# Optimization experiments

Hardware: AMD Instinct MI355X
Metric: run time of the kernel (lower is better)

Reference implementation:

```python
import math
import jax, jax.numpy as jnp
from jax import lax
import numpy as np

D_MODEL = 1024
BATCH = 1
SEQ = 16384
DEPTH = 1
DEC_BATCH = 16
DEC_SEQ = 16
PAST_LEN = 2048

CHUNK = 64
Q_BLOCK = 128
HEAD_DIM = 64
N_DIFF_HEADS = 4
N_FOX_HEADS = 8
A_WIDTH = N_DIFF_HEADS * 2 * HEAD_DIM
B_WIDTH = N_FOX_HEADS * HEAD_DIM
D_FF = ((8 * D_MODEL // 3 + 255) // 256) * 256
NUM_BUCKETS = 32
MAX_DISTANCE = 128
ALPHA = (2 * DEPTH) ** 0.25
BETA = (8 * DEPTH) ** -0.25
FORGET_BIAS = 3.0
LN_EPS = 1e-5
NEG = -1e30
IN_COLS = 3 * A_WIDTH + 3 * B_WIDTH + N_FOX_HEADS + 2 * D_MODEL
SPLITS = [int(v) for v in np.cumsum([A_WIDTH] * 3 + [B_WIDTH] * 3 + [N_FOX_HEADS])]


def layer_norm(x, g, b):
    x32 = x.astype(jnp.float32)
    mu = jnp.mean(x32, axis=-1, keepdims=True)
    var = jnp.mean(jnp.square(x32 - mu), axis=-1, keepdims=True)
    return ((x32 - mu) * lax.rsqrt(var + LN_EPS) * g + b).astype(x.dtype)


def modulation(c, w, b):
    m = jax.nn.silu(c) @ w + b
    return [t[:, None, :] for t in jnp.split(m, 6, axis=-1)]


def t5_bucket(rel):
    nb = NUM_BUCKETS // 2
    ret = jnp.where(rel > 0, nb, 0)
    n = jnp.abs(rel)
    max_exact = nb // 2
    nf = jnp.maximum(n, 1).astype(jnp.float32)
    large = max_exact + (jnp.log(nf / max_exact) / math.log(MAX_DISTANCE / max_exact)
                         * (nb - max_exact)).astype(jnp.int32)
    large = jnp.minimum(large, nb - 1)
    return ret + jnp.where(n < max_exact, n, large)


def mixer_inputs(h, w_in_l, b_forget_l):
    B, T, _ = h.shape
    z = h @ w_in_l
    qa, ka, va, qb, kb, vb, f_logit, gates = jnp.split(z, SPLITS, axis=-1)
    heads_a = lambda a: a.reshape(B, T, N_DIFF_HEADS, 2 * HEAD_DIM)
    heads_b = lambda a: a.reshape(B, T, N_FOX_HEADS, HEAD_DIM)
    logf = jax.nn.log_sigmoid((f_logit + b_forget_l).astype(jnp.float32))
    ga, gb = jnp.split(gates, 2, axis=-1)
    return (heads_a(qa), heads_a(ka), heads_a(va), heads_b(qb), heads_b(kb), heads_b(vb), logf, ga, gb)


def diff_attention(qa, ka, va, q_pos, k_pos, rel_bias, lam):
    mask = (k_pos[None, :] // CHUNK) <= (q_pos[:, None] // CHUNK)
    bias = jnp.transpose(rel_bias[t5_bucket(k_pos[None, :] - q_pos[:, None])], (2, 0, 1)).astype(jnp.float32)
    scale = HEAD_DIM ** -0.5

    def probs(q, k):
        s = jnp.einsum('bqhd,bkhd->bhqk', q, k).astype(jnp.float32) * scale + bias
        return jax.nn.softmax(jnp.where(mask, s, NEG), axis=-1)

    p = probs(qa[..., :HEAD_DIM], ka[..., :HEAD_DIM]) - lam * probs(qa[..., HEAD_DIM:], ka[..., HEAD_DIM:])
    return jnp.einsum('bhqk,bkhe->bqhe', p.astype(va.dtype), va)


def fox_attention(q, k, v, fq, fk, q_pos, k_pos):
    mask = k_pos[None, :] <= q_pos[:, None]
    decay = jnp.transpose(fq, (0, 2, 1))[..., :, None] - jnp.transpose(fk, (0, 2, 1))[..., None, :]
    s = jnp.einsum('bqhd,bkhd->bhqk', q, k).astype(jnp.float32) * (HEAD_DIM ** -0.5) + decay
    p = jax.nn.softmax(jnp.where(mask, s, NEG), axis=-1)
    return jnp.einsum('bhqk,bkhd->bqhd', p.astype(v.dtype), v)


def prompt_attention(qa, ka, va, qb, kb, vb, F, rel_bias, lam):
    B, S = qa.shape[:2]
    k_pos = jnp.arange(S, dtype=jnp.int32)

    def block(i):
        start = i * Q_BLOCK
        sl = lambda a: lax.dynamic_slice_in_dim(a, start, Q_BLOCK, axis=1)
        q_pos = start + jnp.arange(Q_BLOCK, dtype=jnp.int32)
        oa = diff_attention(sl(qa), ka, va, q_pos, k_pos, rel_bias, lam)
        ob = fox_attention(sl(qb), kb, vb, sl(F), F, q_pos, k_pos)
        return oa, ob

    oa, ob = lax.map(block, jnp.arange(S // Q_BLOCK, dtype=jnp.int32))
    unblock = lambda o: jnp.moveaxis(o, 0, 1).reshape(B, S, o.shape[3], o.shape[4])
    return unblock(oa), unblock(ob)


def mixer_output(oa, ob, ga, gb, subln_g_l, w_a, w_b, w_o_l, lam_init):
    B, T = oa.shape[:2]
    oa32 = oa.astype(jnp.float32)
    oa = (oa32 * lax.rsqrt(jnp.mean(jnp.square(oa32), axis=-1, keepdims=True) + LN_EPS)
          * subln_g_l * (1.0 - lam_init)).astype(ob.dtype)
    pa = oa.reshape(B, T, A_WIDTH) @ w_a
    pb = ob.reshape(B, T, B_WIDTH) @ w_b
    return (jax.nn.sigmoid(ga) * pa + jax.nn.sigmoid(gb) * pb) @ w_o_l


def post_mixer(x, y_mix, mod, ln1_g_l, ln1_b_l, ln2_g_l, ln2_b_l, w_ffn_in_l, w_ffn_out_l):
    _, _, gate1, shift2, scale2, gate2 = mod
    x1 = layer_norm(ALPHA * x + gate1 * y_mix, ln1_g_l, ln1_b_l)
    h2 = x1 * (1 + scale2) + shift2
    g, u = jnp.split(h2 @ w_ffn_in_l, 2, axis=-1)
    f = (jax.nn.silu(g) * u) @ w_ffn_out_l
    return layer_norm(ALPHA * x1 + gate2 * f, ln2_g_l, ln2_b_l)


def setup_inputs(seed: int = 0) -> dict:
    key = jax.random.key(seed)
    ks = jax.random.split(key, 32)
    nrm = lambda k, shape, s=1.0: jax.random.normal(k, shape, jnp.float32) * s
    col_scale = jnp.concatenate([
        jnp.ones((2 * A_WIDTH,), jnp.float32), jnp.full((A_WIDTH,), BETA, jnp.float32),
        jnp.ones((2 * B_WIDTH,), jnp.float32), jnp.full((B_WIDTH,), BETA, jnp.float32),
        jnp.ones((N_FOX_HEADS + 2 * D_MODEL,), jnp.float32)])
    return {
        'x_prompt': nrm(ks[0], (BATCH, SEQ, D_MODEL)),
        'x_sample': nrm(ks[1], (DEC_BATCH, DEC_SEQ, D_MODEL)),
        'cache_diff_k': nrm(ks[2], (DEPTH, DEC_BATCH, PAST_LEN, N_DIFF_HEADS, 2 * HEAD_DIM)),
        'cache_diff_v': nrm(ks[3], (DEPTH, DEC_BATCH, PAST_LEN, N_DIFF_HEADS, 2 * HEAD_DIM), BETA),
        'cache_fox_k': nrm(ks[4], (DEPTH, DEC_BATCH, PAST_LEN, N_FOX_HEADS, HEAD_DIM)),
        'cache_fox_v': nrm(ks[5], (DEPTH, DEC_BATCH, PAST_LEN, N_FOX_HEADS, HEAD_DIM), BETA),
        'cache_fox_logf': jax.nn.log_sigmoid(FORGET_BIAS + nrm(ks[6], (DEPTH, DEC_BATCH, PAST_LEN, N_FOX_HEADS))),
        'c_prompt': nrm(ks[7], (BATCH, D_MODEL)),
        'c_sample': nrm(ks[8], (DEC_BATCH, D_MODEL)),
        'w_ada': nrm(ks[9], (DEPTH, D_MODEL, 6 * D_MODEL), D_MODEL ** -0.5),
        'b_ada': nrm(ks[10], (DEPTH, 6 * D_MODEL), 0.02),
        'w_in': nrm(ks[11], (DEPTH, D_MODEL, IN_COLS), D_MODEL ** -0.5) * col_scale,
        'b_forget': FORGET_BIAS + nrm(ks[12], (DEPTH, N_FOX_HEADS), 0.1),
        'lambda_q1': nrm(ks[13], (DEPTH, HEAD_DIM), 0.1),
        'lambda_k1': nrm(ks[14], (DEPTH, HEAD_DIM), 0.1),
        'lambda_q2': nrm(ks[15], (DEPTH, HEAD_DIM), 0.1),
        'lambda_k2': nrm(ks[16], (DEPTH, HEAD_DIM), 0.1),
        'subln_g': 1.0 + nrm(ks[17], (DEPTH, 2 * HEAD_DIM), 0.02),
        'rel_bias': nrm(ks[18], (NUM_BUCKETS, N_DIFF_HEADS), 0.5),
        'w_branch_a': nrm(ks[19], (DEPTH, A_WIDTH, D_MODEL), A_WIDTH ** -0.5 * BETA),
        'w_branch_b': nrm(ks[20], (DEPTH, B_WIDTH, D_MODEL), B_WIDTH ** -0.5 * BETA),
        'w_o': nrm(ks[21], (DEPTH, D_MODEL, D_MODEL), D_MODEL ** -0.5 * BETA),
        'ln1_g': 1.0 + nrm(ks[22], (DEPTH, D_MODEL), 0.02),
        'ln1_b': nrm(ks[23], (DEPTH, D_MODEL), 0.02),
        'ln2_g': 1.0 + nrm(ks[24], (DEPTH, D_MODEL), 0.02),
        'ln2_b': nrm(ks[25], (DEPTH, D_MODEL), 0.02),
        'w_ffn_in': nrm(ks[26], (DEPTH, D_MODEL, 2 * D_FF), D_MODEL ** -0.5 * BETA),
        'w_ffn_out': nrm(ks[27], (DEPTH, D_FF, D_MODEL), D_FF ** -0.5 * BETA),
    }


def reference(x_prompt, x_sample, cache_diff_k, cache_diff_v, cache_fox_k, cache_fox_v, cache_fox_logf,
              c_prompt, c_sample, w_ada, b_ada, w_in, b_forget, lambda_q1, lambda_k1, lambda_q2, lambda_k2,
              subln_g, rel_bias, w_branch_a, w_branch_b, w_o, ln1_g, ln1_b, ln2_g, ln2_b, w_ffn_in, w_ffn_out):
    f32 = jnp.float32
    xp, xs = x_prompt, x_sample
    past = cache_diff_k.shape[2]
    dk_p, dv_p, fk_p, fv_p, fl_p = [], [], [], [], []
    dk_s, dv_s, fk_s, fv_s, fl_s = [], [], [], [], []
    for l in range(DEPTH):
        lam_init = 0.8 - 0.6 * math.exp(-0.3 * l)
        lam = (jnp.exp(jnp.sum(lambda_q1[l].astype(f32) * lambda_k1[l].astype(f32)))
               - jnp.exp(jnp.sum(lambda_q2[l].astype(f32) * lambda_k2[l].astype(f32))) + lam_init)
        ffn_w = (ln1_g[l], ln1_b[l], ln2_g[l], ln2_b[l], w_ffn_in[l], w_ffn_out[l])

        mod_p = modulation(c_prompt, w_ada[l], b_ada[l])
        hp = xp * (1 + mod_p[1]) + mod_p[0]
        qa, ka, va, qb, kb, vb, logf, ga, gb = mixer_inputs(hp, w_in[l], b_forget[l])
        F = jnp.cumsum(logf, axis=1)
        oa, ob = prompt_attention(qa, ka, va, qb, kb, vb, F, rel_bias, lam)
        y_mix = mixer_output(oa, ob, ga, gb, subln_g[l], w_branch_a[l], w_branch_b[l], w_o[l], lam_init)
        xp_next = post_mixer(xp, y_mix, mod_p, *ffn_w)
        dk_p.append(ka); dv_p.append(va); fk_p.append(kb); fv_p.append(vb); fl_p.append(logf.astype(xp.dtype))

        mod_s = modulation(c_sample, w_ada[l], b_ada[l])
        hs = xs * (1 + mod_s[1]) + mod_s[0]
        qa_s, ka_s, va_s, qb_s, kb_s, vb_s, logf_s, ga_s, gb_s = mixer_inputs(hs, w_in[l], b_forget[l])
        T = xs.shape[1]
        k_pos = jnp.arange(past + T, dtype=jnp.int32)
        q_pos = past + jnp.arange(T, dtype=jnp.int32)
        ka_all = jnp.concatenate([cache_diff_k[l], ka_s], axis=1)
        va_all = jnp.concatenate([cache_diff_v[l], va_s], axis=1)
        kb_all = jnp.concatenate([cache_fox_k[l], kb_s], axis=1)
        vb_all = jnp.concatenate([cache_fox_v[l], vb_s], axis=1)
        F_all = jnp.cumsum(jnp.concatenate([cache_fox_logf[l].astype(f32), logf_s], axis=1), axis=1)
        oa_s = diff_attention(qa_s, ka_all, va_all, q_pos, k_pos, rel_bias, lam)
        ob_s = fox_attention(qb_s, kb_all, vb_all, F_all[:, past:], F_all, q_pos, k_pos)
        y_mix_s = mixer_output(oa_s, ob_s, ga_s, gb_s, subln_g[l], w_branch_a[l], w_branch_b[l], w_o[l], lam_init)
        xs_next = post_mixer(xs, y_mix_s, mod_s, *ffn_w)
        dk_s.append(ka_s); dv_s.append(va_s); fk_s.append(kb_s); fv_s.append(vb_s); fl_s.append(logf_s.astype(xs.dtype))

        xp, xs = xp_next, xs_next

    st = lambda lst: jnp.stack(lst, axis=0)
    return (xp, xs, st(dk_p), st(dv_p), st(fk_p), st(fv_p), st(fl_p),
            st(dk_s), st(dv_s), st(fk_s), st(fv_s), st(fl_s))
```

## Files before the change

kernel.hip:

```cpp
#include <hip/hip_runtime.h>
#include <hip/hip_cooperative_groups.h>
#include <cstdint>
#include <cstdio>
namespace cg = cooperative_groups;

#ifndef PROBE_DUP
#define PROBE_DUP -1
#endif
#ifndef PROBE_PV
#define PROBE_PV 0
#endif
#ifndef PROBE_MASK
#define PROBE_MASK 7
#endif
#ifndef MK_N_LAUNCHES
#define MK_N_LAUNCHES 1
#endif

#define LAS __attribute__((address_space(3)))
typedef unsigned short bf16_t;
typedef short bf16x8 __attribute__((ext_vector_type(8)));
typedef short s16x4 __attribute__((ext_vector_type(4)));
typedef float f32x4 __attribute__((ext_vector_type(4)));
typedef float f32x2 __attribute__((ext_vector_type(2)));
// ... 773 lines not shown
    for (; t3 <= NT; t3 += 3) { AP3_STEP(t3, 0); AP3_STEP(t3 + 1, 1); AP3_STEP(t3 + 2, 2); }
    if (wid >= 4) __builtin_amdgcn_s_setprio(0);
    asm volatile("s_waitcnt lgkmcnt(0)\n\ts_barrier" ::: "memory");
    l_run += __shfl_xor(l_run, 32);
    if (hi == 0) wsf[r32] = 1.0f / l_run;
    asm volatile("s_waitcnt lgkmcnt(0)" ::: "memory");
#pragma unroll
    for (int g4 = 0; g4 < 4; ++g4) { const f32x4 a4 = *(const LAS f32x4*)(wsf + 8 * g4 + 4 * hi);
#pragma unroll
        for (int d = 0; d < NDB; ++d)
#pragma unroll
            for (int e = 0; e < 4; ++e) o[d][4 * g4 + e] *= a4[e]; }
#undef AP_ISSUE_K
#undef AP_ISSUE_V
#undef AP_BATCH
#undef AP3_VFL
#undef AP3_VFL1
#undef AP3_FRAG
#undef AP3_GAP
#undef AP3_GROUP
#undef AP3_OCT
#undef AP3_STEP
#undef AP3_FSTEP
#undef AP3_QK
#undef AP3_QKF
#undef AP3_QKS
#undef AP3_KRD
#undef AP3_MM
#undef AP3_DECIDE
}

template <int NDB> __device__ __forceinline__ void store_o(const f32x16 (&o)[NDB], LAS unsigned char* stgb  , bf16_t* dst  , int ld, int lane) {
    const int r32 = lane & 31, hi = lane >> 5;
    constexpr int DVC = 32 * NDB;
    LAS bf16_t* stg = (LAS bf16_t*)stgb;
#pragma unroll
    for (int d = 0; d < NDB; ++d)
#pragma unroll
        for (int r = 0; r < 16; ++r) { const int row = (r & 3) + 8 * (r >> 2) + 4 * hi; stg[row * DVC + 32 * d + r32] = (bf16_t)f2bf(o[d][r]); }
    asm volatile("s_waitcnt lgkmcnt(0)" ::: "memory");
    constexpr int CPR = DVC / 8;
#pragma unroll
    for (int i = 0; i < (32 * CPR) / 64; ++i) { const int c = i * 64 + lane, row = c / CPR, ch = c % CPR;
        const u32x4 v = *(const LAS u32x4*)(stg + row * DVC + ch * 8); *(u32x4*)(dst + (size_t)row * ld + ch * 8) = v; }
    asm volatile("s_waitcnt lgkmcnt(0)" ::: "memory");
}

__device__ __forceinline__ float lambda_full(Frame& F) {
    float a = 0.f, b = 0.f;
    for (int i = 0; i < 64; ++i) { a += F.in[I_LQ1][i] * F.in[I_LK1][i]; b += F.in[I_LQ2][i] * F.in[I_LK2][i]; }
    return __expf(a) - __expf(b) + 0.2f;
}

template <int pv = 0> __device__ __forceinline__ void attn_prompt_fox(Frame& F, int h, int qb) {
    const bf16_t* Q = (const bf16_t*)(F.ws + WS_QB) + h * 64; const bf16_t* K = (const bf16_t*)(F.ws + WS_KB) + h * 64; const bf16_t* V = (const bf16_t*)(F.ws + WS_VB) + h * 64;
    f32x16 o[2];
    const float* Fh = (const float*)(F.ws + WS_FP) + (size_t)h * SEQ;
    int t0 = 0; bool fast;
    { const unsigned* nw = (const unsigned*)(F.ws + WS_CTL) + 256;
      const float qn2 = __uint_as_float(nw[h * 2]) + __uint_as_float(nw[h * 2 + 1]), kn2 = __uint_as_float(nw[16 + h * 2]) + __uint_as_float(nw[16 + h * 2 + 1]);
      const float B = sqrtf(qn2 * kn2) * 1.02f + 0.5f;
      const float thresh = -48.0f - 2.0f * B;
      fast = __builtin_amdgcn_readfirstlane(B <= 60.0f ? 1 : 0) != 0;
      volatile LAS int* cnt = (volatile LAS int*)(F.lds + AT_MISC + 32);
      __syncthreads();
      if (F.tid < 256) { const int t = F.tid; const bool sk = t < 4 * qb && (Fh[qb * 256] - Fh[64 * t + 63]) <= thresh;
          const int c = __popcll(__ballot(sk)); if (F.lane == 0) cnt[F.wave] = c; }
      __syncthreads();
      t0 = cnt[0] + cnt[1] + cnt[2] + cnt[3]; t0 -= t0 % 3; }
    if (fast) attn_pass3<0, 64, pv, true>(F, Q, K, V, qb * 256, 4 * qb + 4, Fh, 0, o, t0); else attn_pass3<0, 64, pv, false>(F, Q, K, V, qb * 256, 4 * qb + 4, Fh, 0, o, t0);
    if (pv != 0 && o[0][0] != 1234.5678f) { __syncthreads(); return; }
    bf16_t* AB = (bf16_t*)(F.ws + WS_AB);
    store_o<2>(o, F.lds + F.wave * 8192, AB + (size_t)(qb * 256 + F.wave * 32) * DM + 512 + h * 64, DM, F.lane);
    __syncthreads();
}
template <int pv = 0> __device__ __forceinline__ void attn_prompt_diff_half(Frame& F, int h, int half, int qb) {
    const bf16_t* Q = (const bf16_t*)(F.ws + WS_QA) + h * 128 + 64 * half; const bf16_t* K = (const bf16_t*)(F.ws + WS_KA) + h * 128 + 64 * half; const bf16_t* V = (const bf16_t*)(F.ws + WS_VA) + h * 128;
    f32x16 o[4];
    bool fast;
    { const unsigned* nw = (const unsigned*)(F.ws + WS_CTL) + 288; const int hh = h * 2 + half;
      const float qn2 = __uint_as_float(nw[hh * 2]) + __uint_as_float(nw[hh * 2 + 1]), kn2 = __uint_as_float(nw[16 + hh * 2]) + __uint_as_float(nw[16 + hh * 2 + 1]);
      float bm = 0.f; for (int b = 0; b < 32; ++b) bm = fmaxf(bm, fabsf(F.in[I_RELB][b * 4 + h] - F.in[I_RELB][15 * 4 + h]));
      const float B = sqrtf(qn2 * kn2) * 1.02f + 0.5f + bm * LOG2E;
      fast = __builtin_amdgcn_readfirstlane(B <= 60.0f ? 1 : 0) != 0; }
    if (fast) attn_pass3<1, 128, pv, true>(F, Q, K, V, qb * 256, 4 * qb + 4, nullptr, h, o); else attn_pass3<1, 128, pv, false>(F, Q, K, V, qb * 256, 4 * qb + 4, nullptr, h, o);
    if (pv != 0 && o[0][0] != 1234.5678f) { __syncthreads(); return; }
    bf16_t* OD = (bf16_t*)(F.ws + (half ? WS_OD2 : WS_OD1));
    store_o<4>(o, F.lds + F.wave * 8192, OD + (size_t)(qb * 256 + F.wave * 32) * 512 + h * 128, 512, F.lane);
    __syncthreads();
}
constexpr int PF_STR = 66, PD_STR = 130;
__device__ __forceinline__ void p_combine(Frame& F) {
    const float lam = lambda_full(F);
    const bf16_t* O1 = (const bf16_t*)(F.ws + WS_OD1); const bf16_t* O2 = (const bf16_t*)(F.ws + WS_OD2); bf16_t* AB = (bf16_t*)(F.ws + WS_AB);
    const int gw = F.bid * 8 + F.wave, NGW = F.G * 8;
    const int c0 = 8 * F.lane;
    float sg[8];
#pragma unroll
    for (int i = 0; i < 8; ++i) sg[i] = F.in[I_SUBG][(c0 & 127) + i] * 0.8f;
    for (int m = gw; m < SEQ; m += NGW) {
        const u32x4 a = *(const u32x4*)(O1 + (size_t)m * 512 + c0), b = *(const u32x4*)(O2 + (size_t)m * 512 + c0);
        float v[8];
        v[0] = bflo(a.x) - lam * bflo(b.x); v[1] = bfhi(a.x) - lam * bfhi(b.x); v[2] = bflo(a.y) - lam * bflo(b.y); v[3] = bfhi(a.y) - lam * bfhi(b.y);
        v[4] = bflo(a.z) - lam * bflo(b.z); v[5] = bfhi(a.z) - lam * bfhi(b.z); v[6] = bflo(a.w) - lam * bflo(b.w); v[7] = bfhi(a.w) - lam * bfhi(b.w);
        float ss = 0.f;
#pragma unroll
        for (int i = 0; i < 8; ++i) ss += v[i] * v[i];
#pragma unroll
        for (int ofs = 1; ofs < 16; ofs <<= 1) ss += __shfl_xor(ss, ofs);
        const float rn = 1.0f / sqrtf(ss * (1.0f / 128.0f) + LN_EPS);
        u32x4 w; w.x = pk2(v[0] * rn * sg[0], v[1] * rn * sg[1]); w.y = pk2(v[2] * rn * sg[2], v[3] * rn * sg[3]); w.z = pk2(v[4] * rn * sg[4], v[5] * rn * sg[5]); w.w = pk2(v[6] * rn * sg[6], v[7] * rn * sg[7]);
        *(u32x4*)(AB + (size_t)m * DM + c0) = w;
    }
    for (int it = gw; it < NSMP; it += NGW) {
        const int b = it >> 4, q = it & 15; const size_t row = (size_t)SEQ + it;
        {
            const int h = F.lane >> 3, cc = (F.lane & 7) * 8; const float* P = (const float*)(F.ws + WS_PF);
            float M = -1e30f;
            for (int s = 0; s < 8; ++s) M = fmaxf(M, P[((size_t)((b * 8 + s) * 8 + h) * 16 + q) * PF_STR + 64]);
            float acc[8], L = 0.f;
#pragma unroll
            for (int i = 0; i < 8; ++i) acc[i] = 0.f;
            for (int s = 0; s < 8; ++s) { const float* pr = P + ((size_t)((b * 8 + s) * 8 + h) * 16 + q) * PF_STR; const float wgt = __builtin_amdgcn_exp2f(pr[64] - M); L += wgt * pr[65];
#pragma unroll
                for (int i = 0; i < 8; ++i) acc[i] += wgt * pr[cc + i]; }
            const float inv = 1.0f / L;
            u32x4 w; w.x = pk2(acc[0] * inv, acc[1] * inv); w.y = pk2(acc[2] * inv, acc[3] * inv); w.z = pk2(acc[4] * inv, acc[5] * inv); w.w = pk2(acc[6] * inv, acc[7] * inv);
            *(u32x4*)(AB + row * DM + 512 + c0) = w; }
        {
            const int h = F.lane >> 4, cc = (F.lane & 15) * 8; const float* P = (const float*)(F.ws + WS_PD);
            float v[8];
#pragma unroll
            for (int i = 0; i < 8; ++i) v[i] = 0.f;
#pragma unroll
            for (int half = 0; half < 2; ++half) {
                float M = -1e30f;
                for (int s = 0; s < 8; ++s) M = fmaxf(M, P[((size_t)((b * 8 + s) * 8 + 2 * h + half) * 16 + q) * PD_STR + 128]);
                float acc[8], L = 0.f;
#pragma unroll
                for (int i = 0; i < 8; ++i) acc[i] = 0.f;
                for (int s = 0; s < 8; ++s) { const float* pr = P + ((size_t)((b * 8 + s) * 8 + 2 * h + half) * 16 + q) * PD_STR; const float wgt = __builtin_amdgcn_exp2f(pr[128] - M); L += wgt * pr[129];
#pragma unroll
                    for (int i = 0; i < 8; ++i) acc[i] += wgt * pr[cc + i]; }
                const float sc = (half ? -lam : 1.0f) / L;
#pragma unroll
                for (int i = 0; i < 8; ++i) v[i] += acc[i] * sc; }
            float ss = 0.f;
#pragma unroll
            for (int i = 0; i < 8; ++i) ss += v[i] * v[i];
#pragma unroll
            for (int ofs = 1; ofs < 16; ofs <<= 1) ss += __shfl_xor(ss, ofs);
            const float rn = 1.0f / sqrtf(ss * (1.0f / 128.0f) + LN_EPS);
            u32x4 w; w.x = pk2(v[0] * rn * sg[0], v[1] * rn * sg[1]); w.y = pk2(v[2] * rn * sg[2], v[3] * rn * sg[3]); w.z = pk2(v[4] * rn * sg[4], v[5] * rn * sg[5]); w.w = pk2(v[6] * rn * sg[6], v[7] * rn * sg[7]);
            *(u32x4*)(AB + row * DM + c0) = w; }
    }
}

constexpr int SM_K = 0, SM_V = 32768, SM_F = 81920, SM_WS = 83968;
template <int KIND  > __device__ __forceinline__ void sample_unit(Frame& F, int b, int s) {
    constexpr int DV = KIND == 0 ? 64 : 128, NDB = DV / 32, VSTR = KIND == 0 ? 192 : 320, VSUB = 16 * VSTR;
    const int lane = lane_id_opaque(), r32 = lane & 31, hi = lane >> 5, w = F.wave, tid = w * 64 + lane;
    const LAS char* lds = (const LAS char*)F.lds;
    LAS float* wsf = (LAS float*)(F.lds + SM_WS) + w * 64;
    const int hb = KIND == 0 ? w : (w >> 1);
    const LAS float* tab = (const LAS float*)(F.lds + AT_TAB) + hb * 192;
    const int q = r32 & 15, qpos = PAST + q;
    const size_t qrow = (size_t)SEQ + b * DEC_T + q;
    const bf16_t* Qp = (const bf16_t*)(F.ws + (KIND == 0 ? WS_QB : WS_QA)) + qrow * 512 + w * 64;
    bf16x8 qr[4];
#pragma unroll
    for (int d0 = 0; d0 < 4; ++d0) qr[d0] = *(const bf16x8*)(Qp + d0 * 16 + hi * 8);
    const float* Fs = (const float*)(F.ws + WS_FS) + (size_t)(b * 8 + w) * SKV;
    const float fq = KIND == 0 ? Fs[qpos] : 0.f;
    const float* Kc = F.in[KIND == 0 ? I_CFK : I_CDK] + (size_t)b * PAST * 512; const float* Vc = F.in[KIND == 0 ? I_CFV : I_CDV] + (size_t)b * PAST * 512;
    const float* Kn = F.out + (KIND == 0 ? O_FKS : O_DKS) + (size_t)b * DEC_T * 512; const float* Vn = F.out + (KIND == 0 ? O_FVS : O_DVS) + (size_t)b * DEC_T * 512;
    const int kr = tid >> 5, c16 = (tid & 31) * 16;
    const int ksub = c16 >> 6, kch = (c16 >> 3) & 7;
    const int kdst = SM_K + ksub * 4096 + kr * 128;
    const int vdst = KIND == 0 ? SM_V + ksub * VSUB + kr * VSTR + kch * 16 : SM_V + (c16 >> 7) * VSUB + kr * VSTR + ((c16 >> 3) & 15) * 16;
    f32x16 o[NDB];
#pragma unroll
    for (int d = 0; d < NDB; ++d) o[d] = f32x16{};
    float m_run = -1e30f, l_run = 0.f;
    f32x4 gkA[4], gvA[4], gkB[4], gvB[4]; float gfA = 0.f, gfB = 0.f;
    const int nt = s == 0 ? 17 : 16;
    auto gload = [&](f32x4 (&gk)[4], f32x4 (&gv)[4], float& gf, int t) {
        const float* ks; const float* vs;
        if (t < 128) { ks = Kc + (size_t)(16 * t + kr) * 512 + c16; vs = Vc + (size_t)(16 * t + kr) * 512 + c16; }
        else { ks = Kn + (size_t)kr * 512 + c16; vs = Vn + (size_t)kr * 512 + c16; }
#pragma unroll
        for (int j = 0; j < 4; ++j) { gk[j] = *(const f32x4*)(ks + 4 * j); gv[j] = *(const f32x4*)(vs + 4 * j); }
        if (KIND == 0 && tid < 128) gf = ((const float*)(F.ws + WS_FS))[(size_t)(b * 8 + (tid >> 4)) * SKV + 16 * t + (tid & 15)];
    };
    auto lwrite = [&](const f32x4 (&gk)[4], const f32x4 (&gv)[4], float gf) {
#pragma unroll
        for (int j = 0; j < 2; ++j) { u32x4 wk, wv;
            wk.x = pk2(gk[2 * j][0], gk[2 * j][1]); wk.y = pk2(gk[2 * j][2], gk[2 * j][3]); wk.z = pk2(gk[2 * j + 1][0], gk[2 * j + 1][1]); wk.w = pk2(gk[2 * j + 1][2], gk[2 * j + 1][3]);
            wv.x = pk2(gv[2 * j][0], gv[2 * j][1]); wv.y = pk2(gv[2 * j][2], gv[2 * j][3]); wv.z = pk2(gv[2 * j + 1][0], gv[2 * j + 1][1]); wv.w = pk2(gv[2 * j + 1][2], gv[2 * j + 1][3]);
            *(LAS u32x4*)(F.lds + kdst + (((kch + j) ^ (kr & 7)) << 4)) = wk;
            *(LAS u32x4*)(F.lds + vdst + j * 16) = wv; }
        if (KIND == 0 && tid < 128) ((LAS float*)(F.lds + SM_F))[tid] = gf;
    };
    gload(gkA, gvA, gfA, s); gload(gkB, gvB, gfB, s + 8);
    __syncthreads();
    { const int sub = tid >> 6, rr = 16 + ((tid >> 2) & 15), cq = (tid & 3) * 32;
      *(LAS u32x4*)(F.lds + SM_K + sub * 4096 + rr * 128 + cq) = (u32x4){0u, 0u, 0u, 0u}; *(LAS u32x4*)(F.lds + SM_K + sub * 4096 + rr * 128 + cq + 16) = (u32x4){0u, 0u, 0u, 0u}; }
    const int vb = SM_V + (KIND == 0 ? w : (w >> 1)) * VSUB + (4 * hi + ((lane & 15) >> 2)) * VSTR + (((lane >> 4) & 1) * 16 + (lane & 3) * 4) * 2;
    auto compute = [&](int t) {
        f32x16 p0 = f32x16{};
#pragma unroll
        for (int d0 = 0; d0 < 4; ++d0) { const bf16x8 kf = *(const LAS bf16x8*)(lds + SM_K + w * 4096 + r32 * 128 + (((2 * d0 + hi) ^ (r32 & 7)) << 4));
            p0 = __builtin_amdgcn_mfma_f32_32x32x16_bf16(kf, qr[d0], p0, 0, 0, 0); }
        const int kv0 = 16 * t + 4 * hi;
        float x[8];
        if (KIND == 0) {
#pragma unroll
            for (int g4 = 0; g4 < 2; ++g4) { const f32x4 fa = *(const LAS f32x4*)(lds + SM_F + (w * 16 + 4 * hi + 8 * g4) * 4);
#pragma unroll
                for (int e = 0; e < 4; ++e) x[4 * g4 + e] = p0[4 * g4 + e] + (fq - fa[e]); }
            if (t == 128) {
#pragma unroll
                for (int r = 0; r < 8; ++r) { const int kv = kv0 + (r & 3) + 8 * (r >> 2); if (kv > qpos) x[r] = -1e30f; } }
        } else {
            if (t < 120) {
#pragma unroll
                for (int r = 0; r < 8; ++r) x[r] = p0[r];
            } else {
#pragma unroll
                for (int r = 0; r < 8; ++r) { const int kv = kv0 + (r & 3) + 8 * (r >> 2); int i0 = kv - qpos + 128; i0 = i0 < 0 ? 0 : i0; x[r] = p0[r] + tab[i0]; } }
        }
        float rm = x[0];
#pragma unroll
        for (int r = 1; r < 8; ++r) rm = fmaxf(rm, x[r]);
        rm = fmaxf(rm, __shfl_xor(rm, 32));
        const float m_new = fmaxf(m_run, rm);
        if (__any(m_new > m_run)) { const float al = __builtin_amdgcn_exp2f(m_run - m_new); l_run *= al; m_run = m_new;
            if (hi == 0) wsf[r32] = al;
            asm volatile("s_waitcnt lgkmcnt(0)" ::: "memory");
#pragma unroll
            for (int g4 = 0; g4 < 2; ++g4) { const f32x4 a4 = *(const LAS f32x4*)(wsf + 8 * g4 + 4 * hi);
#pragma unroll
                for (int d = 0; d < NDB; ++d)
#pragma unroll
                    for (int e = 0; e < 4; ++e) o[d][4 * g4 + e] *= a4[e]; } }
        float rs = 0.f;
#pragma unroll
        for (int r = 0; r < 8; ++r) { x[r] = __builtin_amdgcn_exp2f(x[r] - m_run); rs += x[r]; }
        l_run += rs;
        u32x4 w0; w0.x = pg8::cvt_pk_bf16(x[0], x[1]); w0.y = pg8::cvt_pk_bf16(x[2], x[3]); w0.z = pg8::cvt_pk_bf16(x[4], x[5]); w0.w = pg8::cvt_pk_bf16(x[6], x[7]);
        const bf16x8 pa = __builtin_bit_cast(bf16x8, w0);
#pragma unroll
        for (int d = 0; d < NDB; ++d) { const LAS char* vp = lds + vb + d * 64;
            const s16x4 lo = vtr(vp), hi4 = vtr(vp + 8 * VSTR);
            const bf16x8 vf = (bf16x8){lo[0], lo[1], lo[2], lo[3], hi4[0], hi4[1], hi4[2], hi4[3]};
            o[d] = __builtin_amdgcn_mfma_f32_32x32x16_bf16(pa, vf, o[d], 0, 0, 0); }
    };
    for (int i = 0; i < nt; i += 2) {
        const int t = s + 8 * i;
        lwrite(gkA, gvA, gfA); __syncthreads();
        if (i + 2 < nt) gload(gkA, gvA, gfA, t + 16);
        compute(t);
        __syncthreads();
        if (i + 1 >= nt) break;
        lwrite(gkB, gvB, gfB); __syncthreads();
        if (i + 3 < nt) gload(gkB, gvB, gfB, t + 24);
        compute(t + 8);
        __syncthreads();
    }
    l_run += __shfl_xor(l_run, 32);
    float* P = (float*)(F.ws + (KIND == 0 ? WS_PF : WS_PD)) + ((size_t)((b * 8 + s) * 8 + w) * 16) * (DV + 2);
    { float* P0 = P + (size_t)(4 * hi) * (DV + 2) + r32; float* P1 = P0 + 8 * (DV + 2);
#pragma unroll
      for (int d = 0; d < NDB; ++d)
#pragma unroll
          for (int r = 0; r < 4; ++r) { P0[r * (DV + 2) + 32 * d] = o[d][r]; P1[r * (DV + 2) + 32 * d] = o[d][4 + r]; } }
    if (lane < 16) { P[(size_t)lane * (DV + 2) + DV] = m_run; P[(size_t)lane * (DV + 2) + DV + 1] = l_run; }
}

template <int pv = 0> __device__ __forceinline__ void p3_attention(Frame& F, int mask) {
    LAS float* tab = (LAS float*)(F.lds + AT_TAB);
    for (int i = F.tid; i < 4 * 192; i += 512) { const int h = i / 192, rel = (i % 192) - 128; tab[i] = (F.in[I_RELB][t5_bucket(rel) * 4 + h] - F.in[I_RELB][15 * 4 + h]) * LOG2E; }
    const float lam = lambda_full(F);
    __syncthreads();
    const int x = F.bid & 7, p = (F.bid >> 3) & 31;
    const int spos = F.G == 256 ? (x + p) % 5 : 4;
    for (int j = 0; j < 5; ++j) {
        F.lane = lane_id_opaque(); F.tid = F.wave * 64 + F.lane;
        if (j == spos) {
            if (mask & 4) {
                for (int u = F.bid; u < 256; u += F.G) {
                    F.lane = lane_id_opaque(); F.tid = F.wave * 64 + F.lane;
                    if ((u >> 3) & 1) sample_unit<1>(F, u >> 4, u & 7); else sample_unit<0>(F, u >> 4, u & 7);
                }
            }
        } else if (F.bid < 256) {
            const int i = j - (j > spos ? 1 : 0);
            const int qb = (i & 1) ? p : 63 - p;
            if (i < 2) { if (mask & 1) attn_prompt_diff_half<pv>(F, x >> 1, x & 1, qb); }
            else { if (mask & 2) attn_prompt_fox<pv>(F, x, qb); }
        }
    }
}

#define XB_TMO      128
#define XB_XCNT(j)  (256  + 64 * (j))
#define XB_XSUB(j)  (1280 + 64 * (j))
#define XB_XGEN(j)  (2304 + 64 * (j))
#define XB_TOP      3328
#define XB_TOPGEN   3392
#define XCD_BAR_WORDS 3456
#define XB_SPIN_CAP (1u << 20)
__device__ __forceinline__ unsigned xb_ld(unsigned* p)              { return __hip_atomic_load(p, __ATOMIC_RELAXED, __HIP_MEMORY_SCOPE_AGENT); }
__device__ __forceinline__ unsigned xb_add(unsigned* p, unsigned v) { return __hip_atomic_fetch_add(p, v, __ATOMIC_RELAXED, __HIP_MEMORY_SCOPE_AGENT); }
__device__ __forceinline__ unsigned xb_xcc_id() { return (unsigned)__builtin_amdgcn_s_getreg((3 << 11) | 20) & 0xFu; }
#define XB_SPIN(cond, bar) do { unsigned _sp = 0; while (cond) { __builtin_amdgcn_s_sleep(1); \
    if ((++_sp & 255u) == 0u) { if (xb_ld(&(bar)[XB_TMO])) break; if (_sp > XB_SPIN_CAP) { atomicAdd(&(bar)[XB_TMO], 1u); break; } } } } while (0)
struct XcdBarrier { unsigned* bar; unsigned x; volatile LAS unsigned* st; };
__device__ __forceinline__ XcdBarrier xcd_barrier_post(unsigned* bar, volatile LAS unsigned* st) {
    XcdBarrier b; b.bar = bar; b.x = xb_xcc_id(); b.st = st;
    if (threadIdx.x == 0) (void)xb_add(&bar[XB_XCNT(b.x)], 1u);
    return b;
}
__device__ __forceinline__ void xcd_barrier_complete(unsigned* bar, unsigned x, unsigned& nloc, unsigned& nx) {
    const unsigned G = gridDim.x * gridDim.y * gridDim.z;
    unsigned sum, cnt, mine, sp = 0u;
    for (;;) {
        sum = 0u; cnt = 0u; mine = 0u;
#pragma unroll
        for (unsigned j = 0; j < 16; ++j) { const unsigned c = xb_ld(&bar[XB_XCNT(j)]); sum += c; cnt += (c > 0u) ? 1u : 0u; mine = (j == x) ? c : mine; }
        if (sum == G) break;
        __builtin_amdgcn_s_sleep(1);
        if ((++sp & 255u) == 0u) { if (xb_ld(&bar[XB_TMO])) break; if (sp > XB_SPIN_CAP) { atomicAdd(&bar[XB_TMO], 1u); break; } }
    }
    nloc = mine > 0u ? mine : 1u; nx = cnt > 0u ? cnt : 1u;
}
__device__ __forceinline__ void xcd_barrier(const XcdBarrier& b) {
    asm volatile("s_waitcnt vmcnt(0)" ::: "memory");
    __syncthreads();
    if (threadIdx.x == 0) {
        unsigned* bar = b.bar;
        __builtin_amdgcn_s_waitcnt(0);
        unsigned nloc = b.st[0], nx = b.st[1];
        if (nloc == 0u) { xcd_barrier_complete(bar, b.x, nloc, nx); b.st[0] = nloc; b.st[1] = nx; }
        const unsigned old = xb_add(&bar[XB_XSUB(b.x)], 1u);
        const unsigned gen = old / nloc;
        if (old + 1u == (gen + 1u) * nloc) {
            __builtin_amdgcn_fence(__ATOMIC_RELEASE, "agent");
            asm volatile("s_waitcnt vmcnt(0)" ::: "memory");
            const unsigned og = xb_add(&bar[XB_TOP], 1u);
            const unsigned tg = og / nx;
            if (og + 1u == (tg + 1u) * nx) xb_add(&bar[XB_TOPGEN], 1u);
            else XB_SPIN(xb_ld(&bar[XB_TOPGEN]) == tg, bar);
            __builtin_amdgcn_fence(__ATOMIC_ACQUIRE, "agent");
            xb_add(&bar[XB_XGEN(b.x)], 1u);
            asm volatile("s_waitcnt vmcnt(0)" ::: "memory");
        } else {
            XB_SPIN(xb_ld(&bar[XB_XGEN(b.x)]) == gen, bar);
            __builtin_amdgcn_fence(__ATOMIC_ACQUIRE, "agent");
            asm volatile("s_waitcnt vmcnt(0)" ::: "memory");
        }
    }
    __syncthreads();
}

__global__ void __launch_bounds__(512, 2) mega_fwd(Args args) {
    extern __shared__ __attribute__((aligned(16))) unsigned char lds_raw[];
    Frame F;
    F.lds = (LAS unsigned char*)lds_raw; F.ldsg = lds_raw;
    F.tid = threadIdx.x; F.lane = F.tid & 63; F.wave = __builtin_amdgcn_readfirstlane(F.tid >> 6);
    F.G = gridDim.x; F.bid = blockIdx.x;
    F.in = args.in; F.out = args.out; F.ws = args.ws;
    const int lo = args.ph_lo, hi = args.ph_hi;
    cg::grid_group grid = cg::this_grid();
    const bool fused = (hi - lo) > 1;
    volatile LAS unsigned* bst = (volatile LAS unsigned*)(F.lds + AT_MISC + 16);
    if (F.tid == 0) { bst[0] = 0u; bst[1] = 0u; }
    __syncthreads();
    XcdBarrier xbar; xbar.bar = (unsigned*)(F.ws + WS_CTL) + 1024; xbar.x = 0; xbar.st = bst;
    if (fused) xbar = xcd_barrier_post((unsigned*)(F.ws + WS_CTL) + 1024, bst);
#define IN(k) (lo <= (k) && (k) < hi)
#define PB() do { F.lane = lane_id_opaque(); F.tid = F.wave * 64 + F.lane; } while (0)
#define SEAM(k) do { if (IN(k) && IN((k) + 1)) { xcd_barrier(xbar); } } while (0)
    const float* mod = (const float*)(F.ws + WS_MOD);
    if (IN(0)) { PB(); p0_prologue(F); }
    if (IN(0) && IN(1)) __syncthreads(); else SEAM(0);
    if (IN(1)) { PB(); p1_rows(F, IN(0)); } SEAM(1);
    if (IN(2)) { PB();
        p2_cumsum(F);
        __syncthreads();
        pg8::Gemm g{(const bf16_t*)(F.ws + WS_XN), (const bf16_t*)(F.ws + WS_WIN), 1024, 1024, 1024, 1 << 30, 0, 0};
        pg8::StaticOrder S; S.init(MT / 256, NZ / 256, F.G, F.bid, 0);
        EpiZ E{F.out, F.ws};
        pg8::gemm_phase<EpiZ, pg8::StaticOrder>(F.lds, g, S, E, F.wave);
#if PROBE_DUP == 2
        pg8::gemm_phase<EpiZ, pg8::StaticOrder>(F.lds, g, S, E, F.wave);
#endif
    } SEAM(2);
    if (IN(3)) { PB(); p3_attention(F, 7);
#if PROBE_DUP == 3
        p3_attention<PROBE_PV>(F, PROBE_MASK);
#endif
    } SEAM(3);
    if (IN(10)) { PB(); p_combine(F);
#if PROBE_DUP == 10
        p_combine(F);
#endif
    } if (IN(10) && IN(4)) xcd_barrier(xbar);
    if (IN(4)) { PB();
        pg8::Gemm g{(const bf16_t*)(F.ws + WS_AB), (const bf16_t*)(F.ws + WS_WAB), 1024, 512, 512, 4, 512, 0};
        pg8::StaticOrder S; S.init(MT / 256, 8, F.G, F.bid, 0);
        EpiGate E{(bf16_t*)(F.ws + WS_G), (bf16_t*)(F.ws + WS_G)};
#if PROBE_DUP == 4
        { EpiGate E2{(bf16_t*)(F.ws + WS_G), (bf16_t*)(F.ws + WS_QA)}; pg8::gemm_phase<EpiGate, pg8::StaticOrder>(F.lds, g, S, E2, F.wave); }
#endif
        pg8::gemm_phase<EpiGate, pg8::StaticOrder>(F.lds, g, S, E, F.wave);
    } SEAM(4);
    if (IN(5)) { PB();
        { pg8::Gemm g2{(const bf16_t*)(F.ws + WS_G), (const bf16_t*)(F.ws + WS_WO2), 2048, 2048, 256, 1 << 30, 0, 256};
          pg8::SplitOrder S2; S2.init(4, 8, F.G, F.bid, SEQ / 256); EpiSlab E2{(float*)(F.ws + WS_SLAB)};
          pg8::gemm_phase<EpiSlab, pg8::SplitOrder>(F.lds, g2, S2, E2, F.wave); }
        pg8::Gemm g{(const bf16_t*)(F.ws + WS_G), (const bf16_t*)(F.ws + WS_WO2), 2048, 2048, 2048, 1 << 30, 0, 0};
        pg8::StaticOrder S; S.init(SEQ / 256, 4, F.G, F.bid, 0);
        EpiResLn<false> E{(const void*)F.in[I_XP], mod + 2048, F.in[I_LN1G], F.in[I_LN1B], mod, (bf16_t*)(F.ws + WS_X1B), (bf16_t*)(F.ws + WS_XN), nullptr,
                          PanelStats{(unsigned*)(F.ws + WS_XB1), (unsigned*)(F.ws + WS_CTL) + CTL_LN1, LN_EPS}, F.lds};
        pg8::gemm_phase<EpiResLn<false>, pg8::StaticOrder>(F.lds, g, S, E, F.wave);
    } SEAM(5);
    if (IN(6)) { PB(); ln_rows<false>(F, F.in[I_LN1G], F.in[I_LN1B], 8, 2048);
#if PROBE_DUP == 6
        ln_rows<false>(F, F.in[I_LN1G], F.in[I_LN1B], 8, 2048);
#endif
    } SEAM(6);
    if (IN(7)) { PB();
        pg8::Gemm g{(const bf16_t*)(F.ws + WS_XN), (const bf16_t*)(F.ws + WS_WFI), 1024, 1024, 1024, 1 << 30, 0, 0};
        pg8::StaticOrder S; S.init(MT / 256, NFF2 / 256, F.G, F.bid, 0);
        EpiFfn E{(bf16_t*)(F.ws + WS_ACT)};
        pg8::gemm_phase<EpiFfn, pg8::StaticOrder>(F.lds, g, S, E, F.wave);
#if PROBE_DUP == 7
        pg8::gemm_phase<EpiFfn, pg8::StaticOrder>(F.lds, g, S, E, F.wave);
#endif
    } SEAM(7);
    if (IN(8)) { PB();
        { pg8::Gemm g2{(const bf16_t*)(F.ws + WS_ACT), (const bf16_t*)(F.ws + WS_WFO), DFF, DFF, 256, 1 << 30, 0, 256};
          pg8::SplitOrder S2; S2.init(4, 11, F.G, F.bid, SEQ / 256); EpiSlab E2{(float*)(F.ws + WS_SLAB)};
          pg8::gemm_phase<EpiSlab, pg8::SplitOrder>(F.lds, g2, S2, E2, F.wave); }
        pg8::Gemm g{(const bf16_t*)(F.ws + WS_ACT), (const bf16_t*)(F.ws + WS_WFO), DFF, DFF, DFF, 1 << 30, 0, 0};
        pg8::StaticOrder S; S.init(SEQ / 256, 4, F.G, F.bid, 0);
        EpiResLn<true> E{(const void*)(F.ws + WS_X1B), mod + 5120, F.in[I_LN2G], F.in[I_LN2B], mod, nullptr, nullptr, F.out,
                         PanelStats{(unsigned*)(F.ws + WS_XB2), (unsigned*)(F.ws + WS_CTL) + CTL_LN2, LN_EPS}, F.lds};
        pg8::gemm_phase<EpiResLn<true>, pg8::StaticOrder>(F.lds, g, S, E, F.wave);
    } SEAM(8);
    if (IN(9)) { PB(); ln_rows<true>(F, F.in[I_LN2G], F.in[I_LN2B], 11, 5120);
#if PROBE_DUP == 9
        ln_rows<true>(F, F.in[I_LN2G], F.in[I_LN2B], 11, 5120);
#endif
    }
#undef IN
#undef SEAM
}

extern "C" void kernel_launch(void* const* d_in, const int* in_sizes, int n_in, void* d_out, int out_size, void* d_ws, size_t ws_size, hipStream_t stream) {
    static int grid = 0;
    if (grid == 0) {
        if (n_in != 28 || (size_t)out_size != O_END || ws_size < WS_END) { fprintf(stderr, "kernel_launch: unexpected shapes (n_in %d out %d ws %zu)\n", n_in, out_size, ws_size); grid = -1; return; }
        int dev = 0, cus = 0, per_cu = 0;
        hipGetDevice(&dev); hipDeviceGetAttribute(&cus, hipDeviceAttributeMultiprocessorCount, dev);
        hipFuncSetAttribute((const void*)mega_fwd, hipFuncAttributeMaxDynamicSharedMemorySize, LDS_BYTES);
        hipOccupancyMaxActiveBlocksPerMultiprocessor(&per_cu, (const void*)mega_fwd, 512, LDS_BYTES);
        if (per_cu < 1) { fprintf(stderr, "kernel_launch: occupancy query says %d blocks per CU\n", per_cu); per_cu = 1; }
        (void)hipGetLastError();
        grid = cus;
    }
    if (grid < 0) return;
    hipMemsetAsync((char*)d_ws + WS_CTL, 0, CTL_BYTES, stream);
    Args a{};
    for (int i = 0; i < 28; ++i) a.in[i] = (const float*)d_in[i];
    a.out = (float*)d_out; a.ws = (unsigned char*)d_ws;
#if MK_N_LAUNCHES == 1
    a.ph_lo = 0; a.ph_hi = NPH;
    void* kargs[] = {&a};
    hipError_t e = hipLaunchCooperativeKernel((const void*)mega_fwd, dim3(grid), dim3(512), kargs, LDS_BYTES, stream);
    if (e != hipSuccess) fprintf(stderr, "cooperative launch failed: %s\n", hipGetErrorString(e));
#else
    { const int seq[NPH] = {0, 1, 2, 3, 10, 4, 5, 6, 7, 8, 9}; for (int i = 0; i < NPH; ++i) { a.ph_lo = seq[i]; a.ph_hi = seq[i] + 1; hipLaunchKernelGGL(mega_fwd, dim3(grid), dim3(512), LDS_BYTES, stream, a); } }
#endif
}
```

Measured before the change: 1.323 ms.

## Replace grid barriers before sample LN rows with slab-completion counters

The full grid barriers between the out-projection/FFN-out GEMM phases and the sample-row LayerNorm phases are replaced by a targeted counter. Blocks that produced split-K slab tiles publish their count to a control word after a release fence, and the LN-row pass waits on that counter instead of on every block. This lets blocks move past the seam without waiting for the slowest prompt GEMM tiles. In exchange it relies on the control words being reset and on correct fences, and it moves the row LN into the same phase block.

After: 1.313 ms. No clear change (-0.8%).

```diff
diff --git a/kernel.hip b/kernel.hip
--- a/kernel.hip
+++ b/kernel.hip
@@ -1099,6 +1099,20 @@
     }
 }
 
+__device__ __forceinline__ void slab_publish(Frame& F, int word, int nun) {
+    int n = 0; for (int L = F.bid; L < nun; L += F.G) ++n;
+    asm volatile("s_waitcnt vmcnt(0)" ::: "memory");
+    __syncthreads();
+    if (F.tid == 0 && n > 0) { __builtin_amdgcn_fence(__ATOMIC_RELEASE, "agent"); asm volatile("s_waitcnt vmcnt(0)" ::: "memory");
+        __hip_atomic_fetch_add((unsigned*)(F.ws + WS_CTL) + word, (unsigned)n, __ATOMIC_RELAXED, __HIP_MEMORY_SCOPE_AGENT); }
+}
+__device__ __forceinline__ void slab_wait(Frame& F, int word, int nun) {
+    if (F.tid == 0) { unsigned* w = (unsigned*)(F.ws + WS_CTL) + word; unsigned sp = 0;
+        while (__hip_atomic_load(w, __ATOMIC_RELAXED, __HIP_MEMORY_SCOPE_AGENT) < (unsigned)nun && ++sp < (1u << 22)) __builtin_amdgcn_s_sleep(2);
+        __builtin_amdgcn_fence(__ATOMIC_ACQUIRE, "agent"); asm volatile("s_waitcnt vmcnt(0)" ::: "memory"); }
+    __syncthreads();
+}
+
 #define XB_TMO      128
 #define XB_XCNT(j)  (256  + 64 * (j))
 #define XB_XSUB(j)  (1280 + 64 * (j))
@@ -1215,18 +1229,15 @@
     if (IN(5)) { PB();
         { pg8::Gemm g2{(const bf16_t*)(F.ws + WS_G), (const bf16_t*)(F.ws + WS_WO2), 2048, 2048, 256, 1 << 30, 0, 256};
           pg8::SplitOrder S2; S2.init(4, 8, F.G, F.bid, SEQ / 256); EpiSlab E2{(float*)(F.ws + WS_SLAB)};
-          pg8::gemm_phase<EpiSlab, pg8::SplitOrder>(F.lds, g2, S2, E2, F.wave); }
+          pg8::gemm_phase<EpiSlab, pg8::SplitOrder>(F.lds, g2, S2, E2, F.wave); slab_publish(F, 322, 32); }
         pg8::Gemm g{(const bf16_t*)(F.ws + WS_G), (const bf16_t*)(F.ws + WS_WO2), 2048, 2048, 2048, 1 << 30, 0, 0};
         pg8::StaticOrder S; S.init(SEQ / 256, 4, F.G, F.bid, 0);
         EpiResLn<false> E{(const void*)F.in[I_XP], mod + 2048, F.in[I_LN1G], F.in[I_LN1B], mod, (bf16_t*)(F.ws + WS_X1B), (bf16_t*)(F.ws + WS_XN), nullptr,
                           PanelStats{(unsigned*)(F.ws + WS_XB1), (unsigned*)(F.ws + WS_CTL) + CTL_LN1, LN_EPS}, F.lds};
         pg8::gemm_phase<EpiResLn<false>, pg8::StaticOrder>(F.lds, g, S, E, F.wave);
-    } SEAM(5);
-    if (IN(6)) { PB(); ln_rows<false>(F, F.in[I_LN1G], F.in[I_LN1B], 8, 2048);
-#if PROBE_DUP == 6
-        ln_rows<false>(F, F.in[I_LN1G], F.in[I_LN1B], 8, 2048);
-#endif
-    } SEAM(6);
+        PB(); slab_wait(F, 322, 32); ln_rows<false>(F, F.in[I_LN1G], F.in[I_LN1B], 8, 2048);
+    } if (IN(5) && IN(7)) xcd_barrier(xbar);
+
     if (IN(7)) { PB();
         pg8::Gemm g{(const bf16_t*)(F.ws + WS_XN), (const bf16_t*)(F.ws + WS_WFI), 1024, 1024, 1024, 1 << 30, 0, 0};
         pg8::StaticOrder S; S.init(MT / 256, NFF2 / 256, F.G, F.bid, 0);
@@ -1239,17 +1250,13 @@
     if (IN(8)) { PB();
         { pg8::Gemm g2{(const bf16_t*)(F.ws + WS_ACT), (const bf16_t*)(F.ws + WS_WFO), DFF, DFF, 256, 1 << 30, 0, 256};
           pg8::SplitOrder S2; S2.init(4, 11, F.G, F.bid, SEQ / 256); EpiSlab E2{(float*)(F.ws + WS_SLAB)};
-          pg8::gemm_phase<EpiSlab, pg8::SplitOrder>(F.lds, g2, S2, E2, F.wave); }
+          pg8::gemm_phase<EpiSlab, pg8::SplitOrder>(F.lds, g2, S2, E2, F.wave); slab_publish(F, 323, 44); }
         pg8::Gemm g{(const bf16_t*)(F.ws + WS_ACT), (const bf16_t*)(F.ws + WS_WFO), DFF, DFF, DFF, 1 << 30, 0, 0};
         pg8::StaticOrder S; S.init(SEQ / 256, 4, F.G, F.bid, 0);
         EpiResLn<true> E{(const void*)(F.ws + WS_X1B), mod + 5120, F.in[I_LN2G], F.in[I_LN2B], mod, nullptr, nullptr, F.out,
                          PanelStats{(unsigned*)(F.ws + WS_XB2), (unsigned*)(F.ws + WS_CTL) + CTL_LN2, LN_EPS}, F.lds};
         pg8::gemm_phase<EpiResLn<true>, pg8::StaticOrder>(F.lds, g, S, E, F.wave);
-    } SEAM(8);
-    if (IN(9)) { PB(); ln_rows<true>(F, F.in[I_LN2G], F.in[I_LN2B], 11, 5120);
-#if PROBE_DUP == 9
-        ln_rows<true>(F, F.in[I_LN2G], F.in[I_LN2B], 11, 5120);
-#endif
+        PB(); slab_wait(F, 323, 44); ln_rows<true>(F, F.in[I_LN2G], F.in[I_LN2B], 11, 5120);
     }
 #undef IN
 #undef SEAM
```
